# Kernel tuning notes

Measured on AMD Instinct MI355X. Metric: run time of the kernel, lower is better.

The kernel has to match this reference:

```python
"""One inference step (1 layer) of a hybrid decoder: parallel branches [A: LongNet-style
dilated sliding-window attention (3 head groups), B: chunked causal gMLP spatial gating]
merged by per-channel sigmoid gates, then a squared-ReLU MLP, all with sandwich RMSNorm.
NoPE.

Inputs:
  x_prompt       (BATCH, SEQ, D_MODEL)        positions 0..SEQ-1
  x_sample       (DEC_BATCH, DEC_SEQ, D_MODEL) positions PAST_LEN..PAST_LEN+DEC_SEQ-1
  cache_kv_w128  (DEPTH, DEC_BATCH, min(128, PAST_LEN), 2, 4, 64)   window buffer, [k, v]
  cache_kv_w512  (DEPTH, DEC_BATCH, min(512, PAST_LEN), 2, 4, 64)
  cache_kv_w2048 (DEPTH, DEC_BATCH, min(2048, PAST_LEN), 2, 4, 64)
  weights with a leading DEPTH axis.
Returns the tuple
  (y_prompt        (BATCH, SEQ, D_MODEL),
   y_sample        (DEC_BATCH, DEC_SEQ, D_MODEL),
   kv_w128_prompt  (DEPTH, BATCH, min(128, SEQ), 2, 4, 64),
   kv_w512_prompt  (DEPTH, BATCH, min(512, SEQ), 2, 4, 64),
   kv_w2048_prompt (DEPTH, BATCH, min(2048, SEQ), 2, 4, 64),
   kv_w128_sample  (DEPTH, DEC_BATCH, DEC_SEQ, 2, 4, 64),   new rows to append to the buffer
   kv_w512_sample  (DEPTH, DEC_BATCH, DEC_SEQ, 2, 4, 64),
   kv_w2048_sample (DEPTH, DEC_BATCH, DEC_SEQ, 2, 4, 64),
   sg_v_sample     (DEPTH, DEC_BATCH, DEC_SEQ, 512))        normalised gMLP gate rows of the open chunk
"""
import jax
import jax.numpy as jnp
from jax import lax


D_MODEL = 1024
BATCH = 8
SEQ = 2048
DEPTH = 1
DEC_BATCH = 128
DEC_SEQ = 4
PAST_LEN = 2048

HEAD_DIM = 64
HEADS_PER_GROUP = 4
DIL_GROUPS = ((128, 1), (512, 4), (2048, 16))
N_DGROUPS = len(DIL_GROUPS)
ATTN_WIDTH = N_DGROUPS * HEADS_PER_GROUP * HEAD_DIM
COMB_WIDTH = HEADS_PER_GROUP * HEAD_DIM
BLOCK = 128
CHUNK = 128
SG_GROUPS = 4
SG_WIDTH = 512
SG_GROUP_DIM = SG_WIDTH // SG_GROUPS
D_FF = 4 * D_MODEL
IN_WIDTH = 3 * ATTN_WIDTH + 2 * SG_WIDTH + 2 * D_MODEL
EPS = 1e-6
NEG = -1e30
SCALE = HEAD_DIM ** -0.5


def rms_norm(x, g):
    xf = x.astype(jnp.float32)
    y = xf * lax.rsqrt(jnp.mean(xf * xf, axis=-1, keepdims=True) + EPS)
    return (y * g.astype(jnp.float32)).astype(x.dtype)


def layer_norm(x, g, b):
    xf = x.astype(jnp.float32)
    mu = jnp.mean(xf, axis=-1, keepdims=True)
    var = jnp.mean(jnp.square(xf - mu), axis=-1, keepdims=True)
    y = (xf - mu) * lax.rsqrt(var + EPS)
    return (y * g.astype(jnp.float32) + b.astype(jnp.float32)).astype(x.dtype)


def project_inputs(h, w_in, b_gate):
    p = h @ w_in
    a = ATTN_WIDTH
    zs = 3 * a
    gs = zs + 2 * SG_WIDTH
    heads = h.shape[:-1] + (N_DGROUPS, HEADS_PER_GROUP, HEAD_DIM)
    q = p[..., :a].reshape(heads)
    k = p[..., a:2 * a].reshape(heads)
    v = p[..., 2 * a:zs].reshape(heads)
    z = jax.nn.gelu(p[..., zs:gs], approximate=False)
    gates = jax.nn.sigmoid((p[..., gs:] + b_gate).astype(jnp.float32)).astype(h.dtype)
    return q, k, v, z[..., :SG_WIDTH], z[..., SG_WIDTH:], gates[..., :D_MODEL], gates[..., D_MODEL:]


def banded_attention(q, k, v, reach):
    n, L, H, hd = q.shape
    nb = -(-L // BLOCK)
    lp = nb * BLOCK
    qb = jnp.pad(q, ((0, 0), (0, lp - L), (0, 0), (0, 0))).reshape(n, nb, BLOCK, H, hd)

    def key_blocks(t):
        tp = jnp.pad(t, ((0, 0), (BLOCK, lp - L), (0, 0), (0, 0))).reshape(n, nb + 1, BLOCK, H, hd)
        return jnp.concatenate([tp[:, :-1], tp[:, 1:]], axis=2)

    kb, vb = key_blocks(k), key_blocks(v)
    s = jnp.einsum('nbqhd,nbkhd->nbhqk', qb, kb).astype(jnp.float32) * SCALE
    qi = jnp.arange(BLOCK)[:, None]
    ki = jnp.arange(2 * BLOCK)[None, :]
    dist = qi + BLOCK - ki
    kpos = (jnp.arange(nb)[:, None, None] - 1) * BLOCK + ki[None]
    mask = (dist >= 0) & (dist <= reach) & (kpos >= 0)
    s = jnp.where(mask[None, :, None], s, NEG)
    lse = jax.nn.logsumexp(s, axis=-1)
    p = jnp.exp(s - lse[..., None]).astype(v.dtype)
    o = jnp.einsum('nbhqk,nbkhd->nbqhd', p, vb).reshape(n, lp, H, hd)[:, :L]
    lse = lse.transpose(0, 1, 3, 2).reshape(n, lp, H)[:, :L]
    return o, lse


def dilated_group_prompt(q, k, v, window, dil):
    b, s, H, hd = q.shape
    L = s // dil

    def to_res(t):
        return t.reshape(b, L, dil, H, hd).transpose(0, 2, 1, 3, 4).reshape(b * dil, L, H, hd)

    o, lse = banded_attention(to_res(q), to_res(k), to_res(v), window // dil)
    o = o.reshape(b, dil, L, H, hd).transpose(0, 2, 1, 3, 4).reshape(b, s, H, hd)
    lse = lse.reshape(b, dil, L, H).transpose(0, 2, 1, 3).reshape(b, s, H)
    return o, lse


def dilated_group_sample(q, k, v, buf, window, dil):
    t = q.shape[1]
    wb = buf.shape[1]
    kc = jnp.concatenate([buf[:, :, 0], k], axis=1)
    vc = jnp.concatenate([buf[:, :, 1], v], axis=1)
    n_keys = window // dil + 1
    idx = wb + jnp.arange(t)[:, None] - dil * jnp.arange(n_keys)[None, :]
    valid = idx >= 0
    idx = jnp.maximum(idx, 0)
    kg = kc[:, idx]
    vg = vc[:, idx]
    s = jnp.einsum('bthd,btjhd->bhtj', q, kg).astype(jnp.float32) * SCALE
    s = jnp.where(valid[None, None], s, NEG)
    lse = jax.nn.logsumexp(s, axis=-1)
    p = jnp.exp(s - lse[..., None]).astype(v.dtype)
    o = jnp.einsum('bhtj,btjhd->bthd', p, vg)
    return o, lse.transpose(0, 2, 1)


def merge_dilations(outs, lses):
    alpha = jax.nn.softmax(jnp.stack(lses, 0), axis=0).astype(outs[0].dtype)
    o = jnp.einsum('gbsh,gbshd->bshd', alpha, jnp.stack(outs, 0))
    return o.reshape(o.shape[:2] + (COMB_WIDTH,))


def spatial_gate_prompt(z1, z2, ln_z_g, ln_z_b, w_spatial, b_spatial):
    b, s, _ = z1.shape
    zn = layer_norm(z2, ln_z_g, ln_z_b).reshape(b, s // CHUNK, CHUNK, SG_GROUPS, SG_GROUP_DIM)
    mix = jnp.einsum('gts,bcsgk->bctgk', jnp.tril(w_spatial), zn) + b_spatial.T[:, :, None]
    return z1 * mix.reshape(b, s, SG_WIDTH)


def spatial_gate_sample(z1, z2, ln_z_g, ln_z_b, w_spatial, b_spatial):
    b, t, _ = z1.shape
    zn = layer_norm(z2, ln_z_g, ln_z_b)
    zg = zn.reshape(b, t, SG_GROUPS, SG_GROUP_DIM)
    mix = jnp.einsum('gts,bsgk->btgk', jnp.tril(w_spatial)[:, :t, :t], zg) + b_spatial[:, :t].T[:, :, None]
    return z1 * mix.reshape(b, t, SG_WIDTH), zn


def run_layer(x, bufs, norm_pre_mix, w_in, b_gate, ln_z_g, ln_z_b, w_spatial, b_spatial,
              w_ao, w_bo, w_out, norm_post_mix, norm_pre_ffn, w_up, w_down, norm_post_ffn):
    h = rms_norm(x, norm_pre_mix)
    q, k, v, z1, z2, g_a, g_b = project_inputs(h, w_in, b_gate)
    outs, lses, kv_new = [], [], []
    for gi, (win, dil) in enumerate(DIL_GROUPS):
        qg, kg, vg = q[:, :, gi], k[:, :, gi], v[:, :, gi]
        if bufs is None:
            o, lse = dilated_group_prompt(qg, kg, vg, win, dil)
            keep = min(win, x.shape[1])
            kv_new.append(jnp.stack([kg[:, -keep:], vg[:, -keep:]], axis=2))
        else:
            o, lse = dilated_group_sample(qg, kg, vg, bufs[gi], win, dil)
            kv_new.append(jnp.stack([kg, vg], axis=2))
        outs.append(o)
        lses.append(lse)
    o_a = merge_dilations(outs, lses)
    if bufs is None:
        o_b = spatial_gate_prompt(z1, z2, ln_z_g, ln_z_b, w_spatial, b_spatial)
        sg_new = None
    else:
        o_b, sg_new = spatial_gate_sample(z1, z2, ln_z_g, ln_z_b, w_spatial, b_spatial)
    merged = g_a * (o_a @ w_ao) + g_b * (o_b @ w_bo)
    x = x + rms_norm(merged @ w_out, norm_post_mix)
    h2 = rms_norm(x, norm_pre_ffn)
    f = jnp.square(jax.nn.relu(h2 @ w_up)) @ w_down
    x = x + rms_norm(f, norm_post_ffn)
    return x, kv_new, sg_new


def setup_inputs(seed: int = 0) -> dict:
    key = jax.random.key(seed)
    ks = jax.random.split(key, 24)
    f32 = jnp.float32

    def nrm(k, shape, scale):
        return jax.random.normal(k, shape, f32) * scale

    def gain(k, n):
        return 1.0 + 0.05 * jax.random.normal(k, (DEPTH, n), f32)

    def cache(k, win):
        return nrm(k, (DEPTH, DEC_BATCH, min(win, PAST_LEN), 2, HEADS_PER_GROUP, HEAD_DIM), 1.0)

    return {
        'x_prompt': nrm(ks[0], (BATCH, SEQ, D_MODEL), 1.0),
        'x_sample': nrm(ks[1], (DEC_BATCH, DEC_SEQ, D_MODEL), 1.0),
        'cache_kv_w128': cache(ks[2], DIL_GROUPS[0][0]),
        'cache_kv_w512': cache(ks[3], DIL_GROUPS[1][0]),
        'cache_kv_w2048': cache(ks[4], DIL_GROUPS[2][0]),
        'norm_pre_mix': gain(ks[5], D_MODEL),
        'w_in': nrm(ks[6], (DEPTH, D_MODEL, IN_WIDTH), D_MODEL ** -0.5),
        'b_gate': nrm(ks[7], (DEPTH, 2 * D_MODEL), 0.02),
        'ln_z_g': gain(ks[8], SG_WIDTH),
        'ln_z_b': nrm(ks[9], (DEPTH, SG_WIDTH), 0.02),
        'w_spatial': nrm(ks[10], (DEPTH, SG_GROUPS, CHUNK, CHUNK), CHUNK ** -0.5),
        'b_spatial': 1.0 + nrm(ks[11], (DEPTH, SG_GROUPS, CHUNK), 0.1),
        'w_ao': nrm(ks[12], (DEPTH, COMB_WIDTH, D_MODEL), COMB_WIDTH ** -0.5),
        'w_bo': nrm(ks[13], (DEPTH, SG_WIDTH, D_MODEL), SG_WIDTH ** -0.5),
        'w_out': nrm(ks[14], (DEPTH, D_MODEL, D_MODEL), D_MODEL ** -0.5),
        'norm_post_mix': gain(ks[15], D_MODEL),
        'norm_pre_ffn': gain(ks[16], D_MODEL),
        'w_up': nrm(ks[17], (DEPTH, D_MODEL, D_FF), D_MODEL ** -0.5),
        'w_down': nrm(ks[18], (DEPTH, D_FF, D_MODEL), D_FF ** -0.5),
        'norm_post_ffn': gain(ks[19], D_MODEL),
    }


def reference(x_prompt, x_sample, cache_kv_w128, cache_kv_w512, cache_kv_w2048,
              norm_pre_mix, w_in, b_gate, ln_z_g, ln_z_b, w_spatial, b_spatial,
              w_ao, w_bo, w_out, norm_post_mix, norm_pre_ffn, w_up, w_down, norm_post_ffn):
    y_p, y_s = x_prompt, x_sample
    kv_p = [[] for _ in DIL_GROUPS]
    kv_s = [[] for _ in DIL_GROUPS]
    sg_s = []
    for l in range(DEPTH):
        weights = (norm_pre_mix[l], w_in[l], b_gate[l], ln_z_g[l], ln_z_b[l], w_spatial[l],
                   b_spatial[l], w_ao[l], w_bo[l], w_out[l], norm_post_mix[l], norm_pre_ffn[l],
                   w_up[l], w_down[l], norm_post_ffn[l])
        y_p, kvp, _ = run_layer(y_p, None, *weights)
        bufs = (cache_kv_w128[l], cache_kv_w512[l], cache_kv_w2048[l])
        y_s, kvs, sgn = run_layer(y_s, bufs, *weights)
        for gi in range(N_DGROUPS):
            kv_p[gi].append(kvp[gi])
            kv_s[gi].append(kvs[gi])
        sg_s.append(sgn)
    return (y_p, y_s,
            jnp.stack(kv_p[0]), jnp.stack(kv_p[1]), jnp.stack(kv_p[2]),
            jnp.stack(kv_s[0]), jnp.stack(kv_s[1]), jnp.stack(kv_s[2]),
            jnp.stack(sg_s))
```

## Files before the change

### kernel.hip

```cpp
#include <hip/hip_runtime.h>
#include <hip/hip_cooperative_groups.h>
#include <cstdio>
#include <cstdint>
namespace cg = cooperative_groups;
namespace pg8 {
#define PG8_LAS __attribute__((address_space(3)))
typedef unsigned short bf16_t;
typedef short bf16x8 __attribute__((ext_vector_type(8)));
typedef float f32x4 __attribute__((ext_vector_type(4)));
typedef unsigned u32x4 __attribute__((ext_vector_type(4)));
constexpr int BM = 256, BK = 64, HALF = 128, HTB = HALF * BK * 2  , STAGE_BYTES = 8 * HTB, NXCD = 8, WGM = 8;

__host__ __device__ __forceinline__ int lds_byte(int r, int c) { const int st = (r >> 4) * 2 + (c >> 5), rr = r & 15, cc = c & 31, ob = rr * 64 + cc * 2; return st * 1024 + (ob ^ (((ob >> 9) & 1) << 5)); }
__host__ __device__ __forceinline__ void stage_rc(int b, int& R, int& C) { const int st = b / 1024, sb = b % 1024, swz = sb ^ (((sb >> 9) & 1) << 5); R = (st >> 1) * 16 + swz / 64; C = (st & 1) * 32 + (swz % 64) / 2; }
__host__ __device__ __forceinline__ int perm32(int rho) { const int n = rho >> 4, i = rho & 15; return 8 * (i >> 2) + 4 * n + (i & 3); }

struct Unit { int pm, pn; };
struct Gemm { const bf16_t* A; const bf16_t* Bt; int M, N, K; };

struct StaticOrder {
    int nM, nN, nwg, G, c;
    __host__ __device__ void init(int M, int N, int G_, int c_) { nM = M / BM; nN = N / BM; nwg = nM * nN; G = G_; c = c_; }
    __host__ __device__ bool next(int i, Unit& u) const {
        const long L = (long)i * G + c; if (L >= nwg) return false;
        int wgid = (int)L; { const int q = nwg / NXCD, r = nwg % NXCD, xcd = wgid % NXCD, off = wgid / NXCD; wgid = (xcd < r ? xcd * (q + 1) : r * (q + 1) + (xcd - r) * q) + off; }
        const int nig = WGM * nN, gid = wgid / nig, fm = gid * WGM, gsz = (nM - fm) < WGM ? (nM - fm) : WGM;
        u.pm = fm + ((wgid % nig) % gsz); u.pn = (wgid % nig) / gsz; return true;
    }
    __device__ __forceinline__ void a_ready(const Unit&) const {}
    __device__ __forceinline__ void done(const Unit&) const {}
};
__device__ __forceinline__ unsigned cvt_pk_bf16(float lo, float hi) { unsigned r; asm volatile("v_cvt_pk_bf16_f32 %0, %1, %2" : "=v"(r) : "v"(lo), "v"(hi)); return r; }
typedef float f32x2 __attribute__((ext_vector_type(2)));
template <class Epi, class Sched, bool ALIGN_EPI = false, bool SP2 = false>
__device__ __forceinline__ void gemm_phase(PG8_LAS unsigned char* lds, const Gemm g, const Sched& S, const Epi& E) {
    int tid_ = threadIdx.x; asm volatile("" : "+v"(tid_));
    const int tid = tid_, wid = __builtin_amdgcn_readfirstlane(tid >> 6), lane = tid & 63, wr = wid >> 2, wc = wid & 3, fr = lane & 15, fq = lane >> 4;
    const int K = g.K, nt = K / BK;
    unsigned voffA[2], voffB[2];
#pragma unroll
    for (int i = 0; i < 2; ++i) { int R, C; stage_rc(tid * 16 + i * 8192, R, C); const int Rb = Epi::PERM ? ((R & ~31) + perm32(R & 31)) : R;
        voffA[i] = (unsigned)(R * K + C) * 2u; voffB[i] = (unsigned)(Rb * K + C) * 2u; }
    const size_t kstep = (size_t)(BK * 2);
    const size_t hstep = (size_t)HALF * K * 2;
    const size_t tstep = 2 * hstep;
    const unsigned ldsw = (unsigned)wid * 1024u;
    const int aoff = lds_byte(wr * 64 + fr, fq * 8), boff = lds_byte(wc * 32 + fr, fq * 8);
#define PG8_SA(b, h) (((b) * 2 + (h)) * HTB)
#define PG8_SB(b, h) ((4 + (b) * 2 + (h)) * HTB)
#define PG8_STAGE(bufoff, gbase, voff) do { _Pragma("unroll") for (int _i = 0; _i < 2; ++_i) \
        __builtin_amdgcn_global_load_lds((const unsigned*)((const char*)(gbase) + (voff)[_i]), (PG8_LAS unsigned*)(lds + (bufoff) + ldsw + _i * 8192), 16, 0, 0); } while (0)
#define PG8_LDA(dst, b, h) do { _Pragma("unroll") for (int m = 0; m < 4; ++m) _Pragma("unroll") for (int k = 0; k < 2; ++k) dst[m][k] = *(const PG8_LAS bf16x8*)(lds + PG8_SA(b, h) + aoff + m * 2048 + k * 1024); } while (0)
#define PG8_LDB(dst, b, h) do { _Pragma("unroll") for (int n = 0; n < 2; ++n) _Pragma("unroll") for (int k = 0; k < 2; ++k) dst[n][k] = *(const PG8_LAS bf16x8*)(lds + PG8_SB(b, h) + boff + n * 2048 + k * 1024); } while (0)
#define PG8_MMA(ai, bj, At, Bt) do { __builtin_amdgcn_s_setprio(1); _Pragma("unroll") for (int m = 0; m < 4; ++m) _Pragma("unroll") for (int n = 0; n < 2; ++n) _Pragma("unroll") for (int k = 0; k < 2; ++k) \
        acc[ai][bj][m][n] = __builtin_amdgcn_mfma_f32_16x16x32_bf16(Bt[n][k], At[m][k], acc[ai][bj][m][n], 0, 0, 0); __builtin_amdgcn_s_setprio(0); } while (0)
#define PG8_WAIT_V(n) asm volatile("s_waitcnt vmcnt(" #n ")" ::: "memory")
#define PG8_WAIT_L(n) asm volatile("s_waitcnt lgkmcnt(" #n ")" ::: "memory")
#define PG8_BAR __builtin_amdgcn_s_barrier()
#define PG8_SCHED __builtin_amdgcn_sched_barrier(0)
    Unit cur, nxt; int ui = 0;
    if (!S.next(0, cur)) return;
    f32x4 acc[2][2][4][2];
#pragma unroll
    for (int a = 0; a < 2; ++a)
#pragma unroll
        for (int b = 0; b < 2; ++b)
#pragma unroll
            for (int m = 0; m < 4; ++m)
#pragma unroll
                for (int n = 0; n < 2; ++n) acc[a][b][m][n] = (f32x4){0.f, 0.f, 0.f, 0.f};
    bf16x8 At[4][2], B0[2][2], B1[2][2];
    const char* cA = (const char*)g.A + (size_t)cur.pm * tstep; const char* cB = (const char*)g.Bt + (size_t)cur.pn * tstep;
    S.a_ready(cur);
    if constexpr (SP2) {
        PG8_STAGE(PG8_SB(0, 0), cB, voffB); PG8_STAGE(PG8_SB(0, 1), cB + hstep, voffB); PG8_STAGE(PG8_SA(0, 0), cA, voffA); PG8_STAGE(PG8_SA(0, 1), cA + hstep, voffA);
        if (wr == 1) PG8_BAR;
        PG8_WAIT_V(2); PG8_BAR;
        PG8_STAGE(PG8_SB(1, 0), cB + kstep, voffB); PG8_STAGE(PG8_SA(1, 0), cA + kstep, voffA); PG8_STAGE(PG8_SB(1, 1), cB + hstep + kstep, voffB);
        PG8_WAIT_V(6); PG8_BAR;
    } else {
        PG8_STAGE(PG8_SB(0, 0), cB, voffB); PG8_STAGE(PG8_SA(0, 0), cA, voffA); PG8_STAGE(PG8_SB(0, 1), cB + hstep, voffB); PG8_STAGE(PG8_SA(0, 1), cA + hstep, voffA);
        if (wr == 1) PG8_BAR;
        PG8_WAIT_V(4); PG8_BAR;
        PG8_STAGE(PG8_SB(1, 0), cB + kstep, voffB); PG8_STAGE(PG8_SA(1, 0), cA + kstep, voffA); PG8_STAGE(PG8_SB(1, 1), cB + hstep + kstep, voffB);
        PG8_WAIT_V(6); PG8_BAR;
    }
    for (;;) {
        const bool has_next = S.next(ui + 1, nxt);
        const char* nA = has_next ? (const char*)g.A + (size_t)nxt.pm * tstep : cA; const char* nB = has_next ? (const char*)g.Bt + (size_t)nxt.pn * tstep : cB;
        for (int t = 0; t < nt; t += 2) {
            const bool last = (t == nt - 2);
            const char* a1 = cA + (size_t)(t + 1) * kstep;
            const char* a2 = last ? nA : cA + (size_t)(t + 2) * kstep; const char* b2 = last ? nB : cB + (size_t)(t + 2) * kstep;
            const char* a3 = a2 + kstep; const char* b3 = b2 + kstep;
            if (last && has_next) S.a_ready(nxt);
            if constexpr (SP2) {
            PG8_LDB(B0, 0, 0); PG8_LDB(B1, 0, 1); PG8_SCHED; PG8_LDA(At, 0, 0); PG8_STAGE(PG8_SA(1, 1), a1 + hstep, voffA);
            PG8_WAIT_V(8); PG8_WAIT_L(0); PG8_BAR; PG8_MMA(0, 0, At, B0); PG8_MMA(0, 1, At, B1); PG8_BAR; PG8_SCHED;
            PG8_LDA(At, 0, 1); PG8_STAGE(PG8_SB(0, 0), b2, voffB); PG8_STAGE(PG8_SB(0, 1), b2 + hstep, voffB); PG8_STAGE(PG8_SA(0, 0), a2, voffA);
            PG8_WAIT_V(8); PG8_WAIT_L(0); PG8_BAR; PG8_MMA(1, 0, At, B0); PG8_MMA(1, 1, At, B1); PG8_BAR; PG8_SCHED;
            PG8_LDB(B0, 1, 0); PG8_LDB(B1, 1, 1); PG8_SCHED; PG8_LDA(At, 1, 0); PG8_STAGE(PG8_SA(0, 1), a2 + hstep, voffA);
            PG8_WAIT_V(8); PG8_WAIT_L(0); PG8_BAR; PG8_MMA(0, 0, At, B0); PG8_MMA(0, 1, At, B1); PG8_BAR; PG8_SCHED;
            PG8_LDA(At, 1, 1); PG8_STAGE(PG8_SB(1, 0), b3, voffB); PG8_STAGE(PG8_SB(1, 1), b3 + hstep, voffB); PG8_STAGE(PG8_SA(1, 0), a3, voffA);
            PG8_WAIT_V(8); PG8_WAIT_L(0); PG8_BAR; PG8_MMA(1, 0, At, B0); PG8_MMA(1, 1, At, B1); PG8_BAR; PG8_SCHED;
            } else {
            PG8_LDB(B0, 0, 0); PG8_SCHED; PG8_LDA(At, 0, 0); PG8_STAGE(PG8_SA(1, 1), a1 + hstep, voffA);
            PG8_WAIT_L(8); PG8_BAR; PG8_WAIT_L(0); PG8_MMA(0, 0, At, B0); PG8_BAR; PG8_SCHED;
            PG8_LDB(B1, 0, 1); PG8_STAGE(PG8_SB(0, 0), b2, voffB);
            PG8_BAR; PG8_WAIT_L(0); PG8_MMA(0, 1, At, B1); PG8_BAR;
            PG8_LDA(At, 0, 1); PG8_STAGE(PG8_SA(0, 0), a2, voffA);
            PG8_BAR; PG8_WAIT_L(0); PG8_MMA(1, 0, At, B0); PG8_BAR; PG8_SCHED;
            PG8_STAGE(PG8_SB(0, 1), b2 + hstep, voffB);
            PG8_WAIT_V(6); PG8_BAR; PG8_MMA(1, 1, At, B1); PG8_BAR;
            PG8_LDB(B0, 1, 0); PG8_SCHED; PG8_LDA(At, 1, 0); PG8_STAGE(PG8_SA(0, 1), a2 + hstep, voffA);
            PG8_WAIT_L(8); PG8_BAR; PG8_WAIT_L(0); PG8_MMA(0, 0, At, B0); PG8_BAR; PG8_SCHED;
            PG8_LDB(B1, 1, 1); PG8_STAGE(PG8_SB(1, 0), b3, voffB);
            PG8_BAR; PG8_WAIT_L(0); PG8_MMA(0, 1, At, B1); PG8_BAR;
            PG8_LDA(At, 1, 1); PG8_STAGE(PG8_SA(1, 0), a3, voffA);
            PG8_BAR; PG8_WAIT_L(0); PG8_MMA(1, 0, At, B0); PG8_BAR; PG8_SCHED;
            PG8_STAGE(PG8_SB(1, 1), b3 + hstep, voffB);
            PG8_WAIT_V(6); PG8_BAR; PG8_MMA(1, 1, At, B1); PG8_BAR;
            }
        }
        if constexpr (ALIGN_EPI) { if (wr == 0) PG8_BAR; }
        if constexpr (!Epi::AFTER_DRAIN) { E(acc, cur, wr, wc, fr, fq); S.done(cur); }
        if (!has_next) break;
#pragma unroll
        for (int a = 0; a < 2; ++a)
#pragma unroll
            for (int b = 0; b < 2; ++b)
#pragma unroll
                for (int m = 0; m < 4; ++m)
#pragma unroll
                    for (int n = 0; n < 2; ++n) acc[a][b][m][n] = (f32x4){0.f, 0.f, 0.f, 0.f};
        cur = nxt; cA = nA; cB = nB; ++ui;
// ... 32 lines not shown
constexpr size_t WS_WAO   = al(WS_WIN + (size_t)NIN * DM * 2);
constexpr size_t WS_WBO   = al(WS_WAO + (size_t)DM * 256 * 2);
constexpr size_t WS_WOUT  = al(WS_WBO + (size_t)DM * 512 * 2);
constexpr size_t WS_WUP   = al(WS_WOUT + (size_t)DM * DM * 2);
constexpr size_t WS_WDN   = al(WS_WUP + (size_t)FF * DM * 2);
constexpr size_t WS_XN    = al(WS_WDN + (size_t)DM * FF * 2);
constexpr size_t WS_QKV   = al(WS_XN + (size_t)MT * DM * 2);
constexpr size_t WS_VT    = al(WS_QKV + (size_t)MT * NQKV * 2);
constexpr size_t WS_Z     = al(WS_VT + (size_t)8 * 3 * 4 * 64 * 2048 * 2);
constexpr size_t WS_G     = al(WS_Z + (size_t)MT * 1024 * 2);
constexpr size_t WS_OA    = al(WS_G + (size_t)MT * 2048 * 2);
constexpr size_t WS_OB    = al(WS_OA + (size_t)MT * 256 * 2);
constexpr size_t WS_T     = al(WS_OB + (size_t)MT * 512 * 2);
constexpr size_t WS_MG    = al(WS_T + (size_t)MT * DM * 4);
constexpr size_t WS_U     = al(WS_MG + (size_t)MT * DM * 2);
constexpr size_t WS_END   = al(WS_U + (size_t)MT * FF * 2);
constexpr int LDS_BYTES = 147456;

__device__ __forceinline__ float bf2f(unsigned short h) { return __builtin_bit_cast(float, (unsigned)h << 16); }
__device__ __forceinline__ float bflo(unsigned w) { return __builtin_bit_cast(float, w << 16); }
__device__ __forceinline__ float bfhi(unsigned w) { return __builtin_bit_cast(float, w & 0xffff0000u); }
__device__ __forceinline__ unsigned f2bf(float f) { unsigned u = __builtin_bit_cast(unsigned, f); return (u + 0x7fffu + ((u >> 16) & 1u)) >> 16; }
__device__ __forceinline__ unsigned pk2(float lo, float hi) { return f2bf(lo) | (f2bf(hi) << 16); }
__device__ __forceinline__ float wave_sum(float v) {
#pragma unroll
    for (int o = 1; o < 64; o <<= 1) v += __shfl_xor(v, o);
    return v;
}
__device__ __forceinline__ f32x4 mfma16(bf16x8 a, bf16x8 b, f32x4 c) { return __builtin_amdgcn_mfma_f32_16x16x32_bf16(a, b, c, 0, 0, 0); }

#define EPI_LOOP for (int ai = 0; ai < 2; ++ai) _Pragma("unroll") for (int m = 0; m < 4; ++m) _Pragma("unroll") for (int bj = 0; bj < 2; ++bj)
// ... 80 lines not shown
        const int row0 = u.pm * 256 + wr * 64 + fr, c0 = u.pn * 256 + wc * 32 + 8 * fq;
#pragma unroll
        EPI_LOOP {
            const int row = row0 + ai * 128 + m * 16, col = c0 + bj * 128;
            const u32x4 gw = *(const u32x4*)(G + (size_t)row * 2048 + 1024 + col);
            const float* t = T + (size_t)row * DM + col;
            f32x4 v0 = *(const f32x4*)t, v1 = *(const f32x4*)(t + 4);
            const f32x4 a0 = acc[ai][bj][m][0], a1 = acc[ai][bj][m][1];
            v0[0] += a0[0] * bflo(gw.x); v0[1] += a0[1] * bfhi(gw.x); v0[2] += a0[2] * bflo(gw.y); v0[3] += a0[3] * bfhi(gw.y);
            v1[0] += a1[0] * bflo(gw.z); v1[1] += a1[1] * bfhi(gw.z); v1[2] += a1[2] * bflo(gw.w); v1[3] += a1[3] * bfhi(gw.w);
            u32x4 w; w.x = cvt_pk_bf16(v0[0], v0[1]); w.y = cvt_pk_bf16(v0[2], v0[3]); w.z = cvt_pk_bf16(v1[0], v1[1]); w.w = cvt_pk_bf16(v1[2], v1[3]);
            *(u32x4*)(MG + (size_t)row * DM + col) = w;
        }
    }
};
struct EpiSS {
    static constexpr bool PERM = true, AFTER_DRAIN = false;
    float* T; float* rss;
    __device__ __forceinline__ void operator()(const f32x4 (&acc)[2][2][4][2], const Unit& u, int wr, int wc, int fr, int fq) const {
        const int row0 = u.pm * 256 + wr * 64 + fr, c0 = u.pn * 256 + wc * 32 + 8 * fq;
#pragma unroll
        for (int ai = 0; ai < 2; ++ai)
#pragma unroll
            for (int m = 0; m < 4; ++m) {
                const int row = row0 + ai * 128 + m * 16; float s = 0.f;
#pragma unroll
                for (int bj = 0; bj < 2; ++bj) {
                    const f32x4 v0 = acc[ai][bj][m][0], v1 = acc[ai][bj][m][1];
                    float* t = T + (size_t)row * DM + c0 + bj * 128;
                    *(f32x4*)t = v0; *(f32x4*)(t + 4) = v1;
                    s += (v0[0] * v0[0] + v0[1] * v0[1]) + (v0[2] * v0[2] + v0[3] * v0[3]) + (v1[0] * v1[0] + v1[1] * v1[1]) + (v1[2] * v1[2] + v1[3] * v1[3]);
                }
                s += __shfl_xor(s, 16); s += __shfl_xor(s, 32);
                if (fq == 0) atomicAdd(rss + row, s);
            }
    }
};
struct EpiUp {
    static constexpr bool PERM = true, AFTER_DRAIN = false;
    bf16_t* U;
    __device__ __forceinline__ void operator()(const f32x4 (&acc)[2][2][4][2], const Unit& u, int wr, int wc, int fr, int fq) const {
        const int row0 = u.pm * 256 + wr * 64 + fr, c0 = u.pn * 256 + wc * 32 + 8 * fq;
#pragma unroll
        EPI_LOOP {
            const int row = row0 + ai * 128 + m * 16, col = c0 + bj * 128;
            f32x4 v0 = acc[ai][bj][m][0], v1 = acc[ai][bj][m][1];
#pragma unroll
            for (int e = 0; e < 4; ++e) { const float a = fmaxf(v0[e], 0.f), b = fmaxf(v1[e], 0.f); v0[e] = a * a; v1[e] = b * b; }
            u32x4 w; w.x = cvt_pk_bf16(v0[0], v0[1]); w.y = cvt_pk_bf16(v0[2], v0[3]); w.z = cvt_pk_bf16(v1[0], v1[1]); w.w = cvt_pk_bf16(v1[2], v1[3]);
            *(u32x4*)(U + (size_t)row * FF + col) = w;
        }
// ... 31 lines not shown
        if (r < I4) { p0_transpose_item(a.in[17], 1024, FF, (bf16_t*)(ws + WS_WUP), scr, r, lane); continue; } r -= I4;
        p0_transpose_item(a.in[18], FF, 1024, (bf16_t*)(ws + WS_WDN), scr, r, lane);
    }
    const float* gain = a.in[5];
    bf16_t* XN = (bf16_t*)(ws + WS_XN);
    for (int row = gw; row < MT; row += NGW) {
        const f32x4* xr = (const f32x4*)xrow_ptr(a, row) + lane;
        f32x4 v[4]; float s = 0.f;
#pragma unroll
        for (int j = 0; j < 4; ++j) { v[j] = xr[64 * j]; s += (v[j][0] * v[j][0] + v[j][1] * v[j][1]) + (v[j][2] * v[j][2] + v[j][3] * v[j][3]); }
        const float r = rsqrtf(wave_sum(s) * (1.f / DM) + EPS);
        u32x2* o = (u32x2*)(XN + (size_t)row * DM) + lane;
#pragma unroll
        for (int j = 0; j < 4; ++j) { const f32x4 g = ((const f32x4*)gain)[lane + 64 * j]; u32x2 w; w.x = pk2(v[j][0] * r * g[0], v[j][1] * r * g[1]); w.y = pk2(v[j][2] * r * g[2], v[j][3] * r * g[3]); o[64 * j] = w; }
    }
    float* rss = (float*)(ws + WS_RSS);
    for (int i = gw * 64 + lane; i < 2 * MT; i += NGW * 64) rss[i] = 0.f;
}

constexpr int OST_ROW = 136;
__device__ __forceinline__ void attn_prompt_unit(int u, const bf16_t* QKV, const bf16_t* VT, bf16_t* OA, LAS unsigned char* lds, int wave, int lane) {
    const int b = u >> 5, blk = (u >> 2) & 7, h = u & 3, s0 = blk * 256;
    const int q = lane & 15, c = lane >> 4;
    LAS float* lse_s = (LAS float*)(lds + 3 * 256 * OST_ROW);
    for (int jj = 0; jj < 6; ++jj) {
        const int g = jj >> 1, sub = 2 * wave + (jj & 1), sh = 2 * g, L = 2048 >> sh;
        int r, m0;
        if (g == 0) { r = 0; m0 = s0 + 16 * sub; } else if (g == 1) { r = sub >> 2; m0 = (s0 >> 2) + 16 * (sub & 3); } else { r = sub; m0 = s0 >> 4; }
        const int ktmin = 9 - (m0 >> 4);
        const bf16_t* qrow = QKV + (size_t)(b * 2048 + ((m0 + q) << sh) + r) * NQKV + g * 256 + h * 64 + 8 * c;
        const bf16x8 qf0 = *(const bf16x8*)qrow, qf1 = *(const bf16x8*)(qrow + 32);
        f32x4 st[9];
// ... 324 lines not shown
#endif
__global__ void __launch_bounds__(512, 2) fwd_megakernel(KArgs a) {
    extern __shared__ __attribute__((aligned(16))) unsigned char lds_raw[];
    cg::grid_group grid = cg::this_grid();
    LAS unsigned char* lds = (LAS unsigned char*)lds_raw;
    const int G = gridDim.x, bid = blockIdx.x, NGW = G * 8;
#define FRESH_IDS int tid_ = threadIdx.x; asm volatile("" : "+v"(tid_)); const int lane = tid_ & 63, wave = __builtin_amdgcn_readfirstlane(tid_ >> 6), gw = bid * 8 + wave; (void)gw; (void)lane;
    unsigned char* ws = a.ws;
    volatile LAS unsigned* bst = (volatile LAS unsigned*)(lds + 131072 + 64);
    if (threadIdx.x < 2) bst[threadIdx.x] = 0u;
    __syncthreads();
    const XcdBarrier xbar = xcd_barrier_post((unsigned*)(ws + WS_BAR), bst);
#define SEAM() xcd_barrier(xbar)
    bf16_t* XN = (bf16_t*)(ws + WS_XN); bf16_t* QKV = (bf16_t*)(ws + WS_QKV); bf16_t* VT = (bf16_t*)(ws + WS_VT); bf16_t* Zb = (bf16_t*)(ws + WS_Z);
    bf16_t* Gb = (bf16_t*)(ws + WS_G); bf16_t* OA = (bf16_t*)(ws + WS_OA); bf16_t* OB = (bf16_t*)(ws + WS_OB); float* T = (float*)(ws + WS_T);
    bf16_t* MG = (bf16_t*)(ws + WS_MG); bf16_t* U = (bf16_t*)(ws + WS_U); float* rss = (float*)(ws + WS_RSS);

    if (PHM & 1) { FRESH_IDS p0_prologue(a, lds, wave, lane, gw, NGW); }
    grid.sync();
    if (PHM & 2) {
        pg8::Gemm g{XN, (const bf16_t*)(ws + WS_WIN), MT, NIN, DM}; pg8::StaticOrder S; S.init(MT, NIN, G, bid);
        EpiIn E{QKV, VT, Zb, Gb, a.out, a.in[7]};
        pg8::gemm_phase<EpiIn, pg8::StaticOrder, true, true>(lds, g, S, E);
#if REP_P1 > 1
        pg8::gemm_phase<EpiIn, pg8::StaticOrder, true, true>(lds, g, S, E);
#endif
    }
    SEAM();
    if (PHM & 4) { FRESH_IDS for (int u = bid; u < 256; u += G) attn_prompt_unit(u, QKV, VT, OA, lds, wave, lane); }
#if REP_A > 1
    if (PHM & 4) { FRESH_IDS for (int u = bid; u < 256; u += G) attn_prompt_unit(u, QKV, VT, OA, lds, wave, lane); }
#endif
    if (PHM & 8) { FRESH_IDS for (int u = bid; u < 512; u += G) sgate_prompt_unit(u, Zb, a.in[8], a.in[9], a.in[10], a.in[11], OB, lds, wave, lane); }
#if REP_B > 1
    if (PHM & 8) { FRESH_IDS for (int u = bid; u < 512; u += G) sgate_prompt_unit(u, Zb, a.in[8], a.in[9], a.in[10], a.in[11], OB, lds, wave, lane); }
#endif
    if (PHM & 16) { FRESH_IDS for (int it = bid; it < MS; it += G) attn_sample_item(it, a, QKV, OA, lds, wave, lane); }
#if REP_C > 1
    if (PHM & 16) { FRESH_IDS for (int it = bid; it < MS; it += G) attn_sample_item(it, a, QKV, OA, lds, wave, lane); }
#endif
    if (PHM & 32) { FRESH_IDS for (int db = gw; db < 128; db += NGW) sgate_sample_item(db, a, Zb, OB, lane); }
    SEAM();
    if (PHM & 64) {
        pg8::Gemm g{OA, (const bf16_t*)(ws + WS_WAO), MT, DM, 256}; pg8::StaticOrder S; S.init(MT, DM, G, bid);
        EpiGateA E{Gb, T};
        pg8::gemm_phase<EpiGateA, pg8::StaticOrder, true, true>(lds, g, S, E);
    }
    if (PHM & 128) {
        pg8::Gemm g{OB, (const bf16_t*)(ws + WS_WBO), MT, DM, 512}; pg8::StaticOrder S; S.init(MT, DM, G, bid);
        EpiGateB E{Gb, T, MG};
        pg8::gemm_phase<EpiGateB, pg8::StaticOrder, true, true>(lds, g, S, E);
    }
    SEAM();
    if (PHM & 256) {
        pg8::Gemm g{MG, (const bf16_t*)(ws + WS_WOUT), MT, DM, DM}; pg8::StaticOrder S; S.init(MT, DM, G, bid);
        EpiSS E{T, rss};
        pg8::gemm_phase<EpiSS, pg8::StaticOrder, true, true>(lds, g, S, E);
    }
    SEAM();
    if (PHM & 512) {
        FRESH_IDS
        const float* g1 = a.in[15]; const float* g2 = a.in[16];
        for (int row = gw; row < MT; row += NGW) {
            const f32x4* xr = (const f32x4*)xrow_ptr(a, row) + lane; const f32x4* tr = (const f32x4*)(T + (size_t)row * DM) + lane;
            const float r1 = rsqrtf(rss[row] * (1.f / DM) + EPS);
            f32x4 v[4]; float s = 0.f;
#pragma unroll
            for (int j = 0; j < 4; ++j) { const f32x4 x = xr[64 * j], t = tr[64 * j], g = ((const f32x4*)g1)[lane + 64 * j];
                v[j] = x + t * r1 * g; s += (v[j][0] * v[j][0] + v[j][1] * v[j][1]) + (v[j][2] * v[j][2] + v[j][3] * v[j][3]); }
            const float r2 = rsqrtf(wave_sum(s) * (1.f / DM) + EPS);
            f32x4* yo = (f32x4*)(a.out + O_Y + (size_t)row * DM) + lane; u32x2* ho = (u32x2*)(XN + (size_t)row * DM) + lane;
#pragma unroll
            for (int j = 0; j < 4; ++j) { const f32x4 g = ((const f32x4*)g2)[lane + 64 * j]; yo[64 * j] = v[j];
                u32x2 w; w.x = pk2(v[j][0] * r2 * g[0], v[j][1] * r2 * g[1]); w.y = pk2(v[j][2] * r2 * g[2], v[j][3] * r2 * g[3]); ho[64 * j] = w; }
        }
    }
    SEAM();
    if (PHM & 1024) {
        pg8::Gemm g{XN, (const bf16_t*)(ws + WS_WUP), MT, FF, DM}; pg8::StaticOrder S; S.init(MT, FF, G, bid);
        EpiUp E{U};
        pg8::gemm_phase<EpiUp, pg8::StaticOrder, true, true>(lds, g, S, E);
#if REP_P5 > 1
        pg8::gemm_phase<EpiUp, pg8::StaticOrder, true, true>(lds, g, S, E);
#endif
    }
    SEAM();
    if (PHM & 2048) {
        pg8::Gemm g{U, (const bf16_t*)(ws + WS_WDN), MT, DM, FF}; pg8::StaticOrder S; S.init(MT, DM, G, bid);
        EpiSS E{T, rss + MT};
        pg8::gemm_phase<EpiSS, pg8::StaticOrder, true, true>(lds, g, S, E);
    }
    SEAM();
#if REP_SYNC > 0
    for (int i = 0; i < REP_SYNC; ++i) grid.sync();
#endif
    if (PHM & 4096) {
        FRESH_IDS
        const float* g3 = a.in[19];
        for (int row = gw; row < MT; row += NGW) {
            const f32x4* tr = (const f32x4*)(T + (size_t)row * DM) + lane; f32x4* yo = (f32x4*)(a.out + O_Y + (size_t)row * DM) + lane;
            const float r3 = rsqrtf(rss[MT + row] * (1.f / DM) + EPS);
#pragma unroll
            for (int j = 0; j < 4; ++j) { const f32x4 g = ((const f32x4*)g3)[lane + 64 * j]; yo[64 * j] = yo[64 * j] + tr[64 * j] * r3 * g; }
        }
    }
}

extern "C" void kernel_launch(void* const* d_in, const int* in_sizes, int n_in, void* d_out, int out_size, void* d_ws, size_t ws_size, hipStream_t stream) {
    static int grid_blocks = 0;
    if (grid_blocks == 0) {
        if (n_in != 20 || ws_size < WS_END) { fprintf(stderr, "kernel_launch: unexpected n_in %d / ws_size %zu (need %zu)\n", n_in, ws_size, (size_t)WS_END); grid_blocks = -1; return; }
        int dev = 0, cus = 0, per_cu = 0;
        (void)hipGetDevice(&dev);
        (void)hipDeviceGetAttribute(&cus, hipDeviceAttributeMultiprocessorCount, dev);
        (void)hipFuncSetAttribute((const void*)fwd_megakernel, hipFuncAttributeMaxDynamicSharedMemorySize, LDS_BYTES);
        (void)hipOccupancyMaxActiveBlocksPerMultiprocessor(&per_cu, (const void*)fwd_megakernel, 512, LDS_BYTES);
        if (per_cu < 1) { fprintf(stderr, "kernel_launch: occupancy query reports %d blocks per CU\n", per_cu); per_cu = 1; }
        if (per_cu > 1) per_cu = 1;
// ... 12 lines not shown
```

Measured before the change: 1.095 ms.

## Split-K the sample-row tail of out/down projections and compute RMS in row passes

The w_out and w_down GEMMs are split: prompt rows (MP) use the normal tiled GEMM, while the 512 sample rows (two 256-row tiles × 4 column tiles) run as a split-K GEMM writing fp32 partials to a new workspace buffer. The later row-wise pass reduces the partials and computes the sum of squares itself. This replaces the atomicAdd-based rss accumulation and removes its zeroing. The aim is to raise parallelism for the small sample GEMM tail, at the cost of extra partial-sum traffic (up to 16 slices) and generalized lda/ldb addressing.

```diff
diff --git a/kernel.hip b/kernel.hip
--- a/kernel.hip
+++ b/kernel.hip
@@ -15,8 +15,8 @@
 __host__ __device__ __forceinline__ void stage_rc(int b, int& R, int& C) { const int st = b / 1024, sb = b % 1024, swz = sb ^ (((sb >> 9) & 1) << 5); R = (st >> 1) * 16 + swz / 64; C = (st & 1) * 32 + (swz % 64) / 2; }
 __host__ __device__ __forceinline__ int perm32(int rho) { const int n = rho >> 4, i = rho & 15; return 8 * (i >> 2) + 4 * n + (i & 3); }
 
-struct Unit { int pm, pn; };
-struct Gemm { const bf16_t* A; const bf16_t* Bt; int M, N, K; };
+struct Unit { int pm, pn, ko, ks; };
+struct Gemm { const bf16_t* A; const bf16_t* Bt; int M, N, K, lda, ldb; };
 
 struct StaticOrder {
     int nM, nN, nwg, G, c;
@@ -25,7 +25,7 @@
         const long L = (long)i * G + c; if (L >= nwg) return false;
         int wgid = (int)L; { const int q = nwg / NXCD, r = nwg % NXCD, xcd = wgid % NXCD, off = wgid / NXCD; wgid = (xcd < r ? xcd * (q + 1) : r * (q + 1) + (xcd - r) * q) + off; }
         const int nig = WGM * nN, gid = wgid / nig, fm = gid * WGM, gsz = (nM - fm) < WGM ? (nM - fm) : WGM;
-        u.pm = fm + ((wgid % nig) % gsz); u.pn = (wgid % nig) / gsz; return true;
+        u.pm = fm + ((wgid % nig) % gsz); u.pn = (wgid % nig) / gsz; u.ko = 0; u.ks = 0; return true;
     }
     __device__ __forceinline__ void a_ready(const Unit&) const {}
     __device__ __forceinline__ void done(const Unit&) const {}
@@ -40,10 +40,10 @@
     unsigned voffA[2], voffB[2];
 #pragma unroll
     for (int i = 0; i < 2; ++i) { int R, C; stage_rc(tid * 16 + i * 8192, R, C); const int Rb = Epi::PERM ? ((R & ~31) + perm32(R & 31)) : R;
-        voffA[i] = (unsigned)(R * K + C) * 2u; voffB[i] = (unsigned)(Rb * K + C) * 2u; }
+        voffA[i] = (unsigned)(R * g.lda + C) * 2u; voffB[i] = (unsigned)(Rb * g.ldb + C) * 2u; }
     const size_t kstep = (size_t)(BK * 2);
-    const size_t hstep = (size_t)HALF * K * 2;
-    const size_t tstep = 2 * hstep;
+    const size_t hstepA = (size_t)HALF * g.lda * 2, hstepB = (size_t)HALF * g.ldb * 2;
+    const size_t tstepA = 2 * hstepA, tstepB = 2 * hstepB;
     const unsigned ldsw = (unsigned)wid * 1024u;
     const int aoff = lds_byte(wr * 64 + fr, fq * 8), boff = lds_byte(wc * 32 + fr, fq * 8);
 #define PG8_SA(b, h) (((b) * 2 + (h)) * HTB)
@@ -70,24 +70,24 @@
 #pragma unroll
                 for (int n = 0; n < 2; ++n) acc[a][b][m][n] = (f32x4){0.f, 0.f, 0.f, 0.f};
     bf16x8 At[4][2], B0[2][2], B1[2][2];
-    const char* cA = (const char*)g.A + (size_t)cur.pm * tstep; const char* cB = (const char*)g.Bt + (size_t)cur.pn * tstep;
+    const char* cA = (const char*)g.A + (size_t)cur.pm * tstepA + (size_t)cur.ko * 2; const char* cB = (const char*)g.Bt + (size_t)cur.pn * tstepB + (size_t)cur.ko * 2;
     S.a_ready(cur);
     if constexpr (SP2) {
-        PG8_STAGE(PG8_SB(0, 0), cB, voffB); PG8_STAGE(PG8_SB(0, 1), cB + hstep, voffB); PG8_STAGE(PG8_SA(0, 0), cA, voffA); PG8_STAGE(PG8_SA(0, 1), cA + hstep, voffA);
+        PG8_STAGE(PG8_SB(0, 0), cB, voffB); PG8_STAGE(PG8_SB(0, 1), cB + hstepB, voffB); PG8_STAGE(PG8_SA(0, 0), cA, voffA); PG8_STAGE(PG8_SA(0, 1), cA + hstepA, voffA);
         if (wr == 1) PG8_BAR;
         PG8_WAIT_V(2); PG8_BAR;
-        PG8_STAGE(PG8_SB(1, 0), cB + kstep, voffB); PG8_STAGE(PG8_SA(1, 0), cA + kstep, voffA); PG8_STAGE(PG8_SB(1, 1), cB + hstep + kstep, voffB);
+        PG8_STAGE(PG8_SB(1, 0), cB + kstep, voffB); PG8_STAGE(PG8_SA(1, 0), cA + kstep, voffA); PG8_STAGE(PG8_SB(1, 1), cB + hstepB + kstep, voffB);
         PG8_WAIT_V(6); PG8_BAR;
     } else {
-        PG8_STAGE(PG8_SB(0, 0), cB, voffB); PG8_STAGE(PG8_SA(0, 0), cA, voffA); PG8_STAGE(PG8_SB(0, 1), cB + hstep, voffB); PG8_STAGE(PG8_SA(0, 1), cA + hstep, voffA);
+        PG8_STAGE(PG8_SB(0, 0), cB, voffB); PG8_STAGE(PG8_SA(0, 0), cA, voffA); PG8_STAGE(PG8_SB(0, 1), cB + hstepB, voffB); PG8_STAGE(PG8_SA(0, 1), cA + hstepA, voffA);
         if (wr == 1) PG8_BAR;
         PG8_WAIT_V(4); PG8_BAR;
-        PG8_STAGE(PG8_SB(1, 0), cB + kstep, voffB); PG8_STAGE(PG8_SA(1, 0), cA + kstep, voffA); PG8_STAGE(PG8_SB(1, 1), cB + hstep + kstep, voffB);
+        PG8_STAGE(PG8_SB(1, 0), cB + kstep, voffB); PG8_STAGE(PG8_SA(1, 0), cA + kstep, voffA); PG8_STAGE(PG8_SB(1, 1), cB + hstepB + kstep, voffB);
         PG8_WAIT_V(6); PG8_BAR;
     }
     for (;;) {
         const bool has_next = S.next(ui + 1, nxt);
-        const char* nA = has_next ? (const char*)g.A + (size_t)nxt.pm * tstep : cA; const char* nB = has_next ? (const char*)g.Bt + (size_t)nxt.pn * tstep : cB;
+        const char* nA = has_next ? (const char*)g.A + (size_t)nxt.pm * tstepA + (size_t)nxt.ko * 2 : cA; const char* nB = has_next ? (const char*)g.Bt + (size_t)nxt.pn * tstepB + (size_t)nxt.ko * 2 : cB;
         for (int t = 0; t < nt; t += 2) {
             const bool last = (t == nt - 2);
             const char* a1 = cA + (size_t)(t + 1) * kstep;
@@ -95,30 +95,30 @@
             const char* a3 = a2 + kstep; const char* b3 = b2 + kstep;
             if (last && has_next) S.a_ready(nxt);
             if constexpr (SP2) {
-            PG8_LDB(B0, 0, 0); PG8_LDB(B1, 0, 1); PG8_SCHED; PG8_LDA(At, 0, 0); PG8_STAGE(PG8_SA(1, 1), a1 + hstep, voffA);
+            PG8_LDB(B0, 0, 0); PG8_LDB(B1, 0, 1); PG8_SCHED; PG8_LDA(At, 0, 0); PG8_STAGE(PG8_SA(1, 1), a1 + hstepA, voffA);
             PG8_WAIT_V(8); PG8_WAIT_L(0); PG8_BAR; PG8_MMA(0, 0, At, B0); PG8_MMA(0, 1, At, B1); PG8_BAR; PG8_SCHED;
-            PG8_LDA(At, 0, 1); PG8_STAGE(PG8_SB(0, 0), b2, voffB); PG8_STAGE(PG8_SB(0, 1), b2 + hstep, voffB); PG8_STAGE(PG8_SA(0, 0), a2, voffA);
+            PG8_LDA(At, 0, 1); PG8_STAGE(PG8_SB(0, 0), b2, voffB); PG8_STAGE(PG8_SB(0, 1), b2 + hstepB, voffB); PG8_STAGE(PG8_SA(0, 0), a2, voffA);
             PG8_WAIT_V(8); PG8_WAIT_L(0); PG8_BAR; PG8_MMA(1, 0, At, B0); PG8_MMA(1, 1, At, B1); PG8_BAR; PG8_SCHED;
-            PG8_LDB(B0, 1, 0); PG8_LDB(B1, 1, 1); PG8_SCHED; PG8_LDA(At, 1, 0); PG8_STAGE(PG8_SA(0, 1), a2 + hstep, voffA);
+            PG8_LDB(B0, 1, 0); PG8_LDB(B1, 1, 1); PG8_SCHED; PG8_LDA(At, 1, 0); PG8_STAGE(PG8_SA(0, 1), a2 + hstepA, voffA);
             PG8_WAIT_V(8); PG8_WAIT_L(0); PG8_BAR; PG8_MMA(0, 0, At, B0); PG8_MMA(0, 1, At, B1); PG8_BAR; PG8_SCHED;
-            PG8_LDA(At, 1, 1); PG8_STAGE(PG8_SB(1, 0), b3, voffB); PG8_STAGE(PG8_SB(1, 1), b3 + hstep, voffB); PG8_STAGE(PG8_SA(1, 0), a3, voffA);
+            PG8_LDA(At, 1, 1); PG8_STAGE(PG8_SB(1, 0), b3, voffB); PG8_STAGE(PG8_SB(1, 1), b3 + hstepB, voffB); PG8_STAGE(PG8_SA(1, 0), a3, voffA);
             PG8_WAIT_V(8); PG8_WAIT_L(0); PG8_BAR; PG8_MMA(1, 0, At, B0); PG8_MMA(1, 1, At, B1); PG8_BAR; PG8_SCHED;
             } else {
-            PG8_LDB(B0, 0, 0); PG8_SCHED; PG8_LDA(At, 0, 0); PG8_STAGE(PG8_SA(1, 1), a1 + hstep, voffA);
+            PG8_LDB(B0, 0, 0); PG8_SCHED; PG8_LDA(At, 0, 0); PG8_STAGE(PG8_SA(1, 1), a1 + hstepA, voffA);
             PG8_WAIT_L(8); PG8_BAR; PG8_WAIT_L(0); PG8_MMA(0, 0, At, B0); PG8_BAR; PG8_SCHED;
             PG8_LDB(B1, 0, 1); PG8_STAGE(PG8_SB(0, 0), b2, voffB);
             PG8_BAR; PG8_WAIT_L(0); PG8_MMA(0, 1, At, B1); PG8_BAR;
             PG8_LDA(At, 0, 1); PG8_STAGE(PG8_SA(0, 0), a2, voffA);
             PG8_BAR; PG8_WAIT_L(0); PG8_MMA(1, 0, At, B0); PG8_BAR; PG8_SCHED;
-            PG8_STAGE(PG8_SB(0, 1), b2 + hstep, voffB);
+            PG8_STAGE(PG8_SB(0, 1), b2 + hstepB, voffB);
             PG8_WAIT_V(6); PG8_BAR; PG8_MMA(1, 1, At, B1); PG8_BAR;
-            PG8_LDB(B0, 1, 0); PG8_SCHED; PG8_LDA(At, 1, 0); PG8_STAGE(PG8_SA(0, 1), a2 + hstep, voffA);
+            PG8_LDB(B0, 1, 0); PG8_SCHED; PG8_LDA(At, 1, 0); PG8_STAGE(PG8_SA(0, 1), a2 + hstepA, voffA);
             PG8_WAIT_L(8); PG8_BAR; PG8_WAIT_L(0); PG8_MMA(0, 0, At, B0); PG8_BAR; PG8_SCHED;
             PG8_LDB(B1, 1, 1); PG8_STAGE(PG8_SB(1, 0), b3, voffB);
             PG8_BAR; PG8_WAIT_L(0); PG8_MMA(0, 1, At, B1); PG8_BAR;
             PG8_LDA(At, 1, 1); PG8_STAGE(PG8_SA(1, 0), a3, voffA);
             PG8_BAR; PG8_WAIT_L(0); PG8_MMA(1, 0, At, B0); PG8_BAR; PG8_SCHED;
-            PG8_STAGE(PG8_SB(1, 1), b3 + hstep, voffB);
+            PG8_STAGE(PG8_SB(1, 1), b3 + hstepB, voffB);
             PG8_WAIT_V(6); PG8_BAR; PG8_MMA(1, 1, At, B1); PG8_BAR;
             }
         }
@@ -181,7 +181,8 @@
 constexpr size_t WS_T     = al(WS_OB + (size_t)MT * 512 * 2);
 constexpr size_t WS_MG    = al(WS_T + (size_t)MT * DM * 4);
 constexpr size_t WS_U     = al(WS_MG + (size_t)MT * DM * 2);
-constexpr size_t WS_END   = al(WS_U + (size_t)MT * FF * 2);
+constexpr size_t WS_TP    = al(WS_U + (size_t)MT * FF * 2);
+constexpr size_t WS_END   = al(WS_TP + (size_t)16 * MS * DM * 4);
 constexpr int LDS_BYTES = 147456;
 
 __device__ __forceinline__ float bf2f(unsigned short h) { return __builtin_bit_cast(float, (unsigned)h << 16); }
@@ -292,27 +293,38 @@
         }
     }
 };
-struct EpiSS {
+struct EpiF32 {
     static constexpr bool PERM = true, AFTER_DRAIN = false;
-    float* T; float* rss;
+    float* T;
     __device__ __forceinline__ void operator()(const f32x4 (&acc)[2][2][4][2], const Unit& u, int wr, int wc, int fr, int fq) const {
         const int row0 = u.pm * 256 + wr * 64 + fr, c0 = u.pn * 256 + wc * 32 + 8 * fq;
 #pragma unroll
-        for (int ai = 0; ai < 2; ++ai)
-#pragma unroll
-            for (int m = 0; m < 4; ++m) {
-                const int row = row0 + ai * 128 + m * 16; float s = 0.f;
-#pragma unroll
-                for (int bj = 0; bj < 2; ++bj) {
-                    const f32x4 v0 = acc[ai][bj][m][0], v1 = acc[ai][bj][m][1];
-                    float* t = T + (size_t)row * DM + c0 + bj * 128;
-                    *(f32x4*)t = v0; *(f32x4*)(t + 4) = v1;
-                    s += (v0[0] * v0[0] + v0[1] * v0[1]) + (v0[2] * v0[2] + v0[3] * v0[3]) + (v1[0] * v1[0] + v1[1] * v1[1]) + (v1[2] * v1[2] + v1[3] * v1[3]);
-                }
-                s += __shfl_xor(s, 16); s += __shfl_xor(s, 32);
-                if (fq == 0) atomicAdd(rss + row, s);
-            }
-    }
+        EPI_LOOP {
+            float* t = T + (size_t)(row0 + ai * 128 + m * 16) * DM + c0 + bj * 128;
+            *(f32x4*)t = acc[ai][bj][m][0]; *(f32x4*)(t + 4) = acc[ai][bj][m][1];
+        }
+    }
+};
+struct EpiPart {
+    static constexpr bool PERM = true, AFTER_DRAIN = false;
+    float* TP;
+    __device__ __forceinline__ void operator()(const f32x4 (&acc)[2][2][4][2], const Unit& u, int wr, int wc, int fr, int fq) const {
+        const int row0 = u.pm * 256 + wr * 64 + fr - MP, c0 = u.pn * 256 + wc * 32 + 8 * fq;
+#pragma unroll
+        EPI_LOOP {
+            float* t = TP + ((size_t)u.ks * MS + row0 + ai * 128 + m * 16) * DM + c0 + bj * 128;
+            *(f32x4*)t = acc[ai][bj][m][0]; *(f32x4*)(t + 4) = acc[ai][bj][m][1];
+        }
+    }
+};
+struct SplitKOrder {
+    int nsplit, ksub, G, c;
+    __device__ bool next(int i, Unit& u) const {
+        const int L = i * G + c; if (L >= 8 * nsplit) return false;
+        const int tile = L & 7; u.pm = 64 + (tile >> 2); u.pn = tile & 3; u.ks = L >> 3; u.ko = u.ks * ksub; return true;
+    }
+    __device__ __forceinline__ void a_ready(const Unit&) const {}
+    __device__ __forceinline__ void done(const Unit&) const {}
 };
 struct EpiUp {
     static constexpr bool PERM = true, AFTER_DRAIN = false;
@@ -374,8 +386,6 @@
 #pragma unroll
         for (int j = 0; j < 4; ++j) { const f32x4 g = ((const f32x4*)gain)[lane + 64 * j]; u32x2 w; w.x = pk2(v[j][0] * r * g[0], v[j][1] * r * g[1]); w.y = pk2(v[j][2] * r * g[2], v[j][3] * r * g[3]); o[64 * j] = w; }
     }
-    float* rss = (float*)(ws + WS_RSS);
-    for (int i = gw * 64 + lane; i < 2 * MT; i += NGW * 64) rss[i] = 0.f;
 }
 
 constexpr int OST_ROW = 136;
@@ -730,12 +740,12 @@
 #define SEAM() xcd_barrier(xbar)
     bf16_t* XN = (bf16_t*)(ws + WS_XN); bf16_t* QKV = (bf16_t*)(ws + WS_QKV); bf16_t* VT = (bf16_t*)(ws + WS_VT); bf16_t* Zb = (bf16_t*)(ws + WS_Z);
     bf16_t* Gb = (bf16_t*)(ws + WS_G); bf16_t* OA = (bf16_t*)(ws + WS_OA); bf16_t* OB = (bf16_t*)(ws + WS_OB); float* T = (float*)(ws + WS_T);
-    bf16_t* MG = (bf16_t*)(ws + WS_MG); bf16_t* U = (bf16_t*)(ws + WS_U); float* rss = (float*)(ws + WS_RSS);
+    bf16_t* MG = (bf16_t*)(ws + WS_MG); bf16_t* U = (bf16_t*)(ws + WS_U); float* TP = (float*)(ws + WS_TP);
 
     if (PHM & 1) { FRESH_IDS p0_prologue(a, lds, wave, lane, gw, NGW); }
     grid.sync();
     if (PHM & 2) {
-        pg8::Gemm g{XN, (const bf16_t*)(ws + WS_WIN), MT, NIN, DM}; pg8::StaticOrder S; S.init(MT, NIN, G, bid);
+        pg8::Gemm g{XN, (const bf16_t*)(ws + WS_WIN), MT, NIN, DM, DM, DM}; pg8::StaticOrder S; S.init(MT, NIN, G, bid);
         EpiIn E{QKV, VT, Zb, Gb, a.out, a.in[7]};
         pg8::gemm_phase<EpiIn, pg8::StaticOrder, true, true>(lds, g, S, E);
 #if REP_P1 > 1
@@ -758,32 +768,49 @@
     if (PHM & 32) { FRESH_IDS for (int db = gw; db < 128; db += NGW) sgate_sample_item(db, a, Zb, OB, lane); }
     SEAM();
     if (PHM & 64) {
-        pg8::Gemm g{OA, (const bf16_t*)(ws + WS_WAO), MT, DM, 256}; pg8::StaticOrder S; S.init(MT, DM, G, bid);
+        pg8::Gemm g{OA, (const bf16_t*)(ws + WS_WAO), MT, DM, 256, 256, 256}; pg8::StaticOrder S; S.init(MT, DM, G, bid);
         EpiGateA E{Gb, T};
         pg8::gemm_phase<EpiGateA, pg8::StaticOrder, true, true>(lds, g, S, E);
     }
     if (PHM & 128) {
-        pg8::Gemm g{OB, (const bf16_t*)(ws + WS_WBO), MT, DM, 512}; pg8::StaticOrder S; S.init(MT, DM, G, bid);
+        pg8::Gemm g{OB, (const bf16_t*)(ws + WS_WBO), MT, DM, 512, 512, 512}; pg8::StaticOrder S; S.init(MT, DM, G, bid);
         EpiGateB E{Gb, T, MG};
         pg8::gemm_phase<EpiGateB, pg8::StaticOrder, true, true>(lds, g, S, E);
     }
     SEAM();
     if (PHM & 256) {
-        pg8::Gemm g{MG, (const bf16_t*)(ws + WS_WOUT), MT, DM, DM}; pg8::StaticOrder S; S.init(MT, DM, G, bid);
-        EpiSS E{T, rss};
-        pg8::gemm_phase<EpiSS, pg8::StaticOrder, true, true>(lds, g, S, E);
+        pg8::Gemm g{MG, (const bf16_t*)(ws + WS_WOUT), MP, DM, DM, DM, DM}; pg8::StaticOrder S; S.init(MP, DM, G, bid);
+        EpiF32 E{T};
+        pg8::gemm_phase<EpiF32, pg8::StaticOrder, true, true>(lds, g, S, E);
+        pg8::Gemm g2{MG, (const bf16_t*)(ws + WS_WOUT), MT, DM, 256, DM, DM}; SplitKOrder S2{4, 256, G, bid};
+        EpiPart E2{TP};
+        pg8::gemm_phase<EpiPart, SplitKOrder, true, true>(lds, g2, S2, E2);
     }
     SEAM();
     if (PHM & 512) {
         FRESH_IDS
         const float* g1 = a.in[15]; const float* g2 = a.in[16];
         for (int row = gw; row < MT; row += NGW) {
-            const f32x4* xr = (const f32x4*)xrow_ptr(a, row) + lane; const f32x4* tr = (const f32x4*)(T + (size_t)row * DM) + lane;
-            const float r1 = rsqrtf(rss[row] * (1.f / DM) + EPS);
+            const f32x4* xr = (const f32x4*)xrow_ptr(a, row) + lane;
+            f32x4 t[4]; float s1 = 0.f;
+            if (row < MP) {
+                const f32x4* tr = (const f32x4*)(T + (size_t)row * DM) + lane;
+#pragma unroll
+                for (int j = 0; j < 4; ++j) t[j] = tr[64 * j];
+            } else {
+#pragma unroll
+                for (int j = 0; j < 4; ++j) t[j] = (f32x4){0.f, 0.f, 0.f, 0.f};
+                for (int ks = 0; ks < 4; ++ks) { const f32x4* tr = (const f32x4*)(TP + ((size_t)ks * MS + row - MP) * DM) + lane;
+#pragma unroll
+                    for (int j = 0; j < 4; ++j) t[j] += tr[64 * j]; }
+            }
+#pragma unroll
+            for (int j = 0; j < 4; ++j) s1 += (t[j][0] * t[j][0] + t[j][1] * t[j][1]) + (t[j][2] * t[j][2] + t[j][3] * t[j][3]);
+            const float r1 = rsqrtf(wave_sum(s1) * (1.f / DM) + EPS);
             f32x4 v[4]; float s = 0.f;
 #pragma unroll
-            for (int j = 0; j < 4; ++j) { const f32x4 x = xr[64 * j], t = tr[64 * j], g = ((const f32x4*)g1)[lane + 64 * j];
-                v[j] = x + t * r1 * g; s += (v[j][0] * v[j][0] + v[j][1] * v[j][1]) + (v[j][2] * v[j][2] + v[j][3] * v[j][3]); }
+            for (int j = 0; j < 4; ++j) { const f32x4 x = xr[64 * j], g = ((const f32x4*)g1)[lane + 64 * j];
+                v[j] = x + t[j] * r1 * g; s += (v[j][0] * v[j][0] + v[j][1] * v[j][1]) + (v[j][2] * v[j][2] + v[j][3] * v[j][3]); }
             const float r2 = rsqrtf(wave_sum(s) * (1.f / DM) + EPS);
             f32x4* yo = (f32x4*)(a.out + O_Y + (size_t)row * DM) + lane; u32x2* ho = (u32x2*)(XN + (size_t)row * DM) + lane;
 #pragma unroll
@@ -793,7 +820,7 @@
     }
     SEAM();
     if (PHM & 1024) {
-        pg8::Gemm g{XN, (const bf16_t*)(ws + WS_WUP), MT, FF, DM}; pg8::StaticOrder S; S.init(MT, FF, G, bid);
+        pg8::Gemm g{XN, (const bf16_t*)(ws + WS_WUP), MT, FF, DM, DM, DM}; pg8::StaticOrder S; S.init(MT, FF, G, bid);
         EpiUp E{U};
         pg8::gemm_phase<EpiUp, pg8::StaticOrder, true, true>(lds, g, S, E);
 #if REP_P5 > 1
@@ -802,9 +829,12 @@
     }
     SEAM();
     if (PHM & 2048) {
-        pg8::Gemm g{U, (const bf16_t*)(ws + WS_WDN), MT, DM, FF}; pg8::StaticOrder S; S.init(MT, DM, G, bid);
-        EpiSS E{T, rss + MT};
-        pg8::gemm_phase<EpiSS, pg8::StaticOrder, true, true>(lds, g, S, E);
+        pg8::Gemm g{U, (const bf16_t*)(ws + WS_WDN), MP, DM, FF, FF, FF}; pg8::StaticOrder S; S.init(MP, DM, G, bid);
+        EpiF32 E{T};
+        pg8::gemm_phase<EpiF32, pg8::StaticOrder, true, true>(lds, g, S, E);
+        pg8::Gemm g2{U, (const bf16_t*)(ws + WS_WDN), MT, DM, 256, FF, FF}; SplitKOrder S2{16, 256, G, bid};
+        EpiPart E2{TP};
+        pg8::gemm_phase<EpiPart, SplitKOrder, true, true>(lds, g2, S2, E2);
     }
     SEAM();
 #if REP_SYNC > 0
@@ -814,10 +844,24 @@
         FRESH_IDS
         const float* g3 = a.in[19];
         for (int row = gw; row < MT; row += NGW) {
-            const f32x4* tr = (const f32x4*)(T + (size_t)row * DM) + lane; f32x4* yo = (f32x4*)(a.out + O_Y + (size_t)row * DM) + lane;
-            const float r3 = rsqrtf(rss[MT + row] * (1.f / DM) + EPS);
-#pragma unroll
-            for (int j = 0; j < 4; ++j) { const f32x4 g = ((const f32x4*)g3)[lane + 64 * j]; yo[64 * j] = yo[64 * j] + tr[64 * j] * r3 * g; }
+            f32x4* yo = (f32x4*)(a.out + O_Y + (size_t)row * DM) + lane;
+            f32x4 t[4]; float s1 = 0.f;
+            if (row < MP) {
+                const f32x4* tr = (const f32x4*)(T + (size_t)row * DM) + lane;
+#pragma unroll
+                for (int j = 0; j < 4; ++j) t[j] = tr[64 * j];
+            } else {
+#pragma unroll
+                for (int j = 0; j < 4; ++j) t[j] = (f32x4){0.f, 0.f, 0.f, 0.f};
+                for (int ks = 0; ks < 16; ++ks) { const f32x4* tr = (const f32x4*)(TP + ((size_t)ks * MS + row - MP) * DM) + lane;
+#pragma unroll
+                    for (int j = 0; j < 4; ++j) t[j] += tr[64 * j]; }
+            }
+#pragma unroll
+            for (int j = 0; j < 4; ++j) s1 += (t[j][0] * t[j][0] + t[j][1] * t[j][1]) + (t[j][2] * t[j][2] + t[j][3] * t[j][3]);
+            const float r3 = rsqrtf(wave_sum(s1) * (1.f / DM) + EPS);
+#pragma unroll
+            for (int j = 0; j < 4; ++j) { const f32x4 g = ((const f32x4*)g3)[lane + 64 * j]; yo[64 * j] = yo[64 * j] + t[j] * r3 * g; }
         }
     }
 }
```

Result: faster. 1.047 ms (-4.4%).
